# Kernel optimization log

Measured on AMD Instinct MI355X. Metric: run time of the kernel, lower is better.

The kernel has to match this reference:

```python
import jax
import jax.numpy as jnp
from jax import lax
import numpy as np

D_MODEL = 1024
BATCH = 8
SEQ = 2048
DEPTH = 2
DEC_BATCH = 32
DEC_SEQ = 8
PAST_LEN = 16384

N_MIXERS = 2
N_LAYERS_A = (DEPTH + 1) // 2
N_LAYERS_B = DEPTH // 2
EPS = 1e-6
L2_EPS = 1e-6

H_A = 8
DK_A = 128
DV_A = 128
WIDTH_A = H_A * DV_A
CONV_W = 4
CONV_DIM = H_A * (2 * DK_A + DV_A)
CHUNK = 64
W_IN_A = CONV_DIM + WIDTH_A + 2 * H_A

H_B = 8
DH_B = 128
DIL_GROUPS = ((128, 1), (512, 4), (2048, 16))
N_GROUPS = len(DIL_GROUPS)
WIDTH_B = H_B * DH_B
W_IN_B = 3 * N_GROUPS * WIDTH_B + WIDTH_B
ATTN_SCALE = DH_B ** -0.5


def rms_norm(x, g):
    xf = x.astype(jnp.float32)
    y = xf * lax.rsqrt(jnp.mean(xf * xf, axis=-1, keepdims=True) + EPS)
    return (y * g.astype(jnp.float32)).astype(x.dtype)


def l2_normalize(x):
    xf = x.astype(jnp.float32)
    return xf * lax.rsqrt(jnp.sum(xf * xf, axis=-1, keepdims=True) + L2_EPS)


def ada_modulate(x, c, norm_g, ada_w, ada_b):
    mod = jnp.einsum('bd,de->be', jax.nn.silu(c), ada_w) + ada_b
    shift, scale, gate = jnp.split(mod[:, None, :], 3, axis=-1)
    h = rms_norm(x, norm_g) * (1 + scale) + shift
    return h, gate


def causal_conv_silu(u, buf, w):
    L = u.shape[1]
    ext = jnp.concatenate([buf.astype(u.dtype), u], axis=1)
    y = ext[:, 0:L] * w[0]
    for i in range(1, CONV_W):
        y = y + ext[:, i:i + L] * w[i]
    return jax.nn.silu(y), ext[:, L:]


def gated_delta_rule(q, k, v, g, beta, S0):
    B, L, H, DK = q.shape
    DV = v.shape[-1]
    C = min(CHUNK, L)
    pad = (-L) % C
    if pad:
        pw = ((0, 0), (0, pad), (0, 0), (0, 0))
        q, k, v = jnp.pad(q, pw), jnp.pad(k, pw), jnp.pad(v, pw)
        g, beta = jnp.pad(g, pw[:3]), jnp.pad(beta, pw[:3])
    n = (L + pad) // C

    def blocks(t):
        t = t.reshape((B, n, C, H) + t.shape[3:])
        return jnp.moveaxis(t, (1, 3), (0, 2))

    qc, kc, vc, bc = blocks(q), blocks(k), blocks(v), blocks(beta)
    gc = jnp.cumsum(blocks(g), axis=-1)
    pos = jnp.arange(C)
    tril = pos[:, None] >= pos[None, :]
    strict = pos[:, None] > pos[None, :]
    diff = gc[..., :, None] - gc[..., None, :]
    decay = jnp.where(tril, jnp.exp(jnp.where(tril, diff, 0.0)), 0.0)
    kb = kc * bc[..., None]
    n_mat = jnp.where(strict, jnp.einsum('nbhik,nbhjk->nbhij', kb, kc) * decay, 0.0)
    a_mat = n_mat + jnp.eye(C, dtype=n_mat.dtype)
    rhs = jnp.concatenate([vc * bc[..., None], kb * jnp.exp(gc)[..., None]], axis=-1)
    sol = lax.linalg.triangular_solve(a_mat, rhs, left_side=True, lower=True, unit_diagonal=True)
    w_val, k_cum = sol[..., :DV], sol[..., DV:]
    qk = jnp.einsum('nbhik,nbhjk->nbhij', qc, kc) * decay
    q_dec = qc * jnp.exp(gc)[..., None]
    k_dec = kc * jnp.exp(gc[..., -1:] - gc)[..., None]
    g_tot = jnp.exp(gc[..., -1])

    def step(S, xs):
        w_c, kcum_c, qk_c, qdec_c, kdec_c, gtot_c = xs
        u = w_c - jnp.einsum('bhck,bhkv->bhcv', kcum_c, S)
        o = jnp.einsum('bhck,bhkv->bhcv', qdec_c, S) + jnp.einsum('bhij,bhjv->bhiv', qk_c, u)
        S = S * gtot_c[..., None, None] + jnp.einsum('bhck,bhcv->bhkv', kdec_c, u)
        return S, o

    S, o = lax.scan(step, S0, (w_val, k_cum, qk, q_dec, k_dec, g_tot))
    o = jnp.moveaxis(o, (0, 2), (1, 3)).reshape(B, n * C, H, DV)[:, :L]
    return o, S


def mixer_a(h, conv_buf, S0, w_in, conv_w, A_log, dt_bias, out_g, w_out):
    B, L, _ = h.shape
    proj = jnp.einsum('bld,de->ble', h, w_in)
    qkv = proj[..., :CONV_DIM]
    z = proj[..., CONV_DIM:CONV_DIM + WIDTH_A]
    a = proj[..., CONV_DIM + WIDTH_A:CONV_DIM + WIDTH_A + H_A]
    b = proj[..., CONV_DIM + WIDTH_A + H_A:]
    qkv, new_buf = causal_conv_silu(qkv, conv_buf, conv_w)
    q = l2_normalize(qkv[..., :H_A * DK_A].reshape(B, L, H_A, DK_A)) * (DK_A ** -0.5)
    k = l2_normalize(qkv[..., H_A * DK_A:2 * H_A * DK_A].reshape(B, L, H_A, DK_A))
    v = qkv[..., 2 * H_A * DK_A:].reshape(B, L, H_A, DV_A).astype(jnp.float32)
    g = -jnp.exp(A_log.astype(jnp.float32)) * jax.nn.softplus(a.astype(jnp.float32) + dt_bias.astype(jnp.float32))
    beta = jax.nn.sigmoid(b.astype(jnp.float32))
    o, S = gated_delta_rule(q, k, v, g, beta, S0.astype(jnp.float32))
    o = rms_norm(o, out_g).reshape(B, L, WIDTH_A) * jax.nn.silu(z.astype(jnp.float32))
    y = jnp.einsum('ble,ed->bld', o.astype(h.dtype), w_out)
    return y, new_buf, S


def dilated_attn_prompt(q, k, v, window, dil):
    B, S, H, Dh = q.shape
    n = window // dil
    Sd = S // dil
    blk = n
    nb = -(-Sd // blk)
    Sp = nb * blk

    def sub(t):
        t = t.reshape(B, Sd, dil, H, Dh).transpose(0, 2, 1, 3, 4)
        t = jnp.pad(t, ((0, 0), (0, 0), (0, Sp - Sd), (0, 0), (0, 0)))
        return t.reshape(B, dil, nb, blk, H, Dh)

    def with_prev(t):
        prev = jnp.pad(t, ((0, 0), (0, 0), (1, 0), (0, 0), (0, 0), (0, 0)))[:, :, :-1]
        return jnp.concatenate([prev, t], axis=3)

    qs = sub(q).astype(jnp.float32)
    kk = with_prev(sub(k)).astype(jnp.float32)
    vv = with_prev(sub(v)).astype(jnp.float32)
    s = jnp.einsum('brnqhe,brnkhe->brnhqk', qs, kk) * ATTN_SCALE
    qi = jnp.arange(nb)[:, None, None] * blk + jnp.arange(blk)[None, :, None]
    ki = jnp.arange(nb)[:, None, None] * blk - blk + jnp.arange(2 * blk)[None, None, :]
    rel = qi - ki
    valid = (rel >= 0) & (rel <= n) & (ki >= 0)
    s = jnp.where(valid[:, None], s, -jnp.inf)
    m = jnp.max(s, axis=-1, keepdims=True)
    p = jnp.exp(s - m)
    l = jnp.sum(p, axis=-1, keepdims=True)
    o = jnp.einsum('brnhqk,brnkhe->brnqhe', p / l, vv)
    lse = (m + jnp.log(l))[..., 0].transpose(0, 1, 2, 4, 3)
    o = o.reshape(B, dil, Sp, H, Dh)[:, :, :Sd].transpose(0, 2, 1, 3, 4).reshape(B, S, H, Dh)
    lse = lse.reshape(B, dil, Sp, H)[:, :, :Sd].transpose(0, 2, 1, 3).reshape(B, S, H)
    return o, lse


def dilated_attn_step(q, k, v, kv_buf, window, dil):
    Bd, L, H, Dh = q.shape
    n = window // dil
    Lbuf = kv_buf.shape[1]
    k_all = jnp.concatenate([kv_buf[:, :, 0].astype(k.dtype), k], axis=1)
    v_all = jnp.concatenate([kv_buf[:, :, 1].astype(v.dtype), v], axis=1)
    idx = Lbuf + jnp.arange(L)[:, None] - dil * jnp.arange(n + 1)[None, :]
    valid = idx >= 0
    idx = jnp.maximum(idx, 0)
    kg = k_all[:, idx].astype(jnp.float32)
    vg = v_all[:, idx].astype(jnp.float32)
    s = jnp.einsum('blhe,blmhe->blhm', q.astype(jnp.float32), kg) * ATTN_SCALE
    s = jnp.where(valid[:, None, :], s, -jnp.inf)
    m = jnp.max(s, axis=-1, keepdims=True)
    p = jnp.exp(s - m)
    l = jnp.sum(p, axis=-1, keepdims=True)
    o = jnp.einsum('blhm,blmhe->blhe', p / l, vg)
    lse = (m + jnp.log(l))[..., 0]
    return o, lse


def mixer_b(h, kv_bufs, w_in, w_out):
    B, L, _ = h.shape
    proj = jnp.einsum('bld,de->ble', h, w_in)
    qkv = proj[..., :3 * N_GROUPS * WIDTH_B].reshape(B, L, 3, N_GROUPS, H_B, DH_B)
    z = proj[..., 3 * N_GROUPS * WIDTH_B:]
    outs, lses, new_kv = [], [], []
    for gi, (window, dil) in enumerate(DIL_GROUPS):
        q, k, v = qkv[:, :, 0, gi], qkv[:, :, 1, gi], qkv[:, :, 2, gi]
        if kv_bufs is None:
            o, lse = dilated_attn_prompt(q, k, v, window, dil)
            keep = min(window, L)
            new_kv.append(jnp.stack([k[:, L - keep:], v[:, L - keep:]], axis=2))
        else:
            o, lse = dilated_attn_step(q, k, v, kv_bufs[gi], window, dil)
            new_kv.append(jnp.stack([k, v], axis=2))
        outs.append(o)
        lses.append(lse)
    wts = jax.nn.softmax(jnp.stack(lses, axis=0), axis=0)
    o = jnp.sum(wts[..., None] * jnp.stack(outs, axis=0), axis=0)
    o = o.reshape(B, L, WIDTH_B) * jax.nn.silu(z.astype(jnp.float32))
    y = jnp.einsum('ble,ed->bld', o.astype(h.dtype), w_out)
    return y, new_kv


def setup_inputs(seed: int = 0) -> dict:
    key = jax.random.key(seed)
    ks = jax.random.split(key, 24)
    f32 = jnp.float32
    n_buf = [min(w, PAST_LEN) for (w, _) in DIL_GROUPS]
    dt = jnp.exp(jax.random.uniform(ks[14], (N_LAYERS_A, H_A), f32) * (np.log(0.1) - np.log(0.001)) + np.log(0.001))
    return {
        'x_prompt': jax.random.normal(ks[0], (BATCH, SEQ, D_MODEL), f32),
        'x_sample': jax.random.normal(ks[1], (DEC_BATCH, DEC_SEQ, D_MODEL), f32),
        'state_delta': 0.1 * jax.random.normal(ks[2], (N_LAYERS_A, DEC_BATCH, H_A, DK_A, DV_A), f32),
        'state_conv': jax.random.normal(ks[3], (N_LAYERS_A, DEC_BATCH, CONV_W - 1, CONV_DIM), f32),
        'cache_kv_w128': jax.random.normal(ks[4], (N_LAYERS_B, DEC_BATCH, n_buf[0], 2, H_B, DH_B), f32),
        'cache_kv_w512': jax.random.normal(ks[5], (N_LAYERS_B, DEC_BATCH, n_buf[1], 2, H_B, DH_B), f32),
        'cache_kv_w2048': jax.random.normal(ks[6], (N_LAYERS_B, DEC_BATCH, n_buf[2], 2, H_B, DH_B), f32),
        'c_prompt': jax.random.normal(ks[7], (BATCH, D_MODEL), f32),
        'c_sample': jax.random.normal(ks[8], (DEC_BATCH, D_MODEL), f32),
        'norm_g': 1.0 + 0.02 * jax.random.normal(ks[9], (DEPTH, D_MODEL), f32),
        'ada_w': 0.5 * D_MODEL ** -0.5 * jax.random.normal(ks[10], (DEPTH, D_MODEL, 3 * D_MODEL), f32),
        'ada_b': 0.01 * jax.random.normal(ks[11], (DEPTH, 3 * D_MODEL), f32),
        'a_w_in': D_MODEL ** -0.5 * jax.random.normal(ks[12], (N_LAYERS_A, D_MODEL, W_IN_A), f32),
        'a_conv_w': CONV_W ** -0.5 * jax.random.normal(ks[13], (N_LAYERS_A, CONV_W, CONV_DIM), f32),
        'a_A_log': jnp.log(jax.random.uniform(ks[15], (N_LAYERS_A, H_A), f32, 1.0, 16.0)),
        'a_dt_bias': dt + jnp.log(-jnp.expm1(-dt)),
        'a_out_norm_g': 1.0 + 0.02 * jax.random.normal(ks[16], (N_LAYERS_A, DV_A), f32),
        'a_w_out': WIDTH_A ** -0.5 * jax.random.normal(ks[17], (N_LAYERS_A, WIDTH_A, D_MODEL), f32),
        'b_w_in': D_MODEL ** -0.5 * jax.random.normal(ks[18], (N_LAYERS_B, D_MODEL, W_IN_B), f32),
        'b_w_out': WIDTH_B ** -0.5 * jax.random.normal(ks[19], (N_LAYERS_B, WIDTH_B, D_MODEL), f32),
        'final_norm_g': 1.0 + 0.02 * jax.random.normal(ks[20], (D_MODEL,), f32),
    }


def reference(x_prompt, x_sample, state_delta, state_conv, cache_kv_w128, cache_kv_w512, cache_kv_w2048,
              c_prompt, c_sample, norm_g, ada_w, ada_b, a_w_in, a_conv_w, a_A_log, a_dt_bias, a_out_norm_g,
              a_w_out, b_w_in, b_w_out, final_norm_g):
    kv_caches = (cache_kv_w128, cache_kv_w512, cache_kv_w2048)
    xp, xs = x_prompt, x_sample
    bp = xp.shape[0]
    delta_p, delta_s, conv_p, conv_s = [], [], [], []
    kv_p = [[] for _ in DIL_GROUPS]
    kv_s = [[] for _ in DIL_GROUPS]
    for layer in range(DEPTH):
        hp, gate_p = ada_modulate(xp, c_prompt, norm_g[layer], ada_w[layer], ada_b[layer])
# ... rest of the reference not shown
```

## Files before the change

### kernel.hip

```cpp
#include <hip/hip_runtime.h>
#include <hip/hip_cooperative_groups.h>
#include <cstdio>
namespace cg = cooperative_groups;

#define LAS __attribute__((address_space(3)))
#define DI __device__ __forceinline__
typedef unsigned short bf16_t;
typedef short bf16x8 __attribute__((ext_vector_type(8)));
typedef short s16x4 __attribute__((ext_vector_type(4)));
typedef float f32x4 __attribute__((ext_vector_type(4)));
typedef float f32x2 __attribute__((ext_vector_type(2)));
typedef unsigned u32x4 __attribute__((ext_vector_type(4)));
typedef unsigned u32x2 __attribute__((ext_vector_type(2)));
typedef __bf16 bf16x2_t __attribute__((ext_vector_type(2)));

constexpr int DM = 1024, MP = 16384, MS = 256, MT = MP + MS;
constexpr int NCH = 2048 + 256;
constexpr float EPS = 1e-6f;
constexpr float QSCALE = 0.08838834764831845f * 1.4426950408889634f;
constexpr int LDS_BYTES = 151552;

constexpr size_t WS_WTA  = 0;
constexpr size_t WS_WTAO = WS_WTA  + (size_t)4096 * 1024 * 2;
constexpr size_t WS_WTB  = WS_WTAO + (size_t)1024 * 1024 * 2;
// ... 388 lines not shown
        }
    }
    __syncthreads();
    LAS float* red = (LAS float*)lds;
#pragma unroll
    for (int b = 0; b < 40; ++b) red[(ks * 40 + b) * 32 + col] = acc[b];
    __syncthreads();
    float* MOD = (float*)(p.ws + WS_MOD);
    for (int idx = tid; idx < 1280; idx += 512) {
        const int b = idx >> 5, c = idx & 31;
        float s = p.in[I_ADAB][l * 3072 + col0 + c];
#pragma unroll
        for (int k16 = 0; k16 < 16; ++k16) s += red[(k16 * 40 + b) * 32 + c];
        MOD[(size_t)(l * 40 + b) * 3072 + col0 + c] = s;
    }
}
struct TileRef { const float* src; bf16_t* dst; int pitch, k0, n0; };
DI TileRef tile_ref(const Params& p, int t) {
    TileRef r; int tt;
    if (t < 512) { r.src = p.in[I_AWIN]; r.dst = (bf16_t*)(p.ws + WS_WTA); r.pitch = 4112; tt = t; }
    else if (t < 640) { r.src = p.in[I_AWOUT]; r.dst = (bf16_t*)(p.ws + WS_WTAO); r.pitch = 1024; tt = t - 512; }
    else if (t < 1920) { r.src = p.in[I_BWIN]; r.dst = (bf16_t*)(p.ws + WS_WTB); r.pitch = 10240; tt = t - 640; }
    else { r.src = p.in[I_BWOUT]; r.dst = (bf16_t*)(p.ws + WS_WTBO); r.pitch = 1024; tt = t - 1920; }
    r.k0 = (tt & 15) * 64; r.n0 = (tt >> 4) * 128; return r;
}
DI void tile_load(const TileRef& r, int tid, f32x4 (&v)[4]) {
#pragma unroll
    for (int i = 0; i < 4; ++i) { const int kk = (tid >> 5) + 16 * i, nn = (tid & 31) * 4; v[i] = *(const f32x4*)(r.src + (size_t)(r.k0 + kk) * r.pitch + r.n0 + nn); }
}
DI void phase_prep(const Params& p, LAS unsigned char* lds) {
    const int bid = blockIdx.x, G = gridDim.x;
    for (int it = bid; it < 192; it += G) ada_item(p, lds, it);
    int t, tstep, tend;
    if (G == 256) { if (bid < 192) { t = bid * 7; tstep = 1; tend = t + 7; } else { t = 1344 + (bid - 192); tstep = 64; tend = 2048; } }
    else { t = bid; tstep = G; tend = 2048; }
    const int tid = TID();
    LAS float* T = (LAS float*)lds;
    f32x4 cur[4], nxt[4];
    TileRef rc, rn;
    if (t < tend) { rc = tile_ref(p, t); tile_load(rc, tid, cur); }
    for (; t < tend; t += tstep) {
        const int tn = t + tstep;
        if (tn < tend) { rn = tile_ref(p, tn); tile_load(rn, tid, nxt); }
        lds_sync();
#pragma unroll
        for (int i = 0; i < 4; ++i) { const int kk = (tid >> 5) + 16 * i, nn = (tid & 31) * 4;
            T[kk * 129 + nn] = cur[i][0]; T[kk * 129 + nn + 1] = cur[i][1]; T[kk * 129 + nn + 2] = cur[i][2]; T[kk * 129 + nn + 3] = cur[i][3]; }
        lds_sync();
#pragma unroll
        for (int q = 0; q < 2; ++q) {
            const int task = tid + 512 * q, nn = task >> 3, kc = task & 7;
            u32x4 w;
            w.x = pk2(T[(kc * 8 + 0) * 129 + nn], T[(kc * 8 + 1) * 129 + nn]); w.y = pk2(T[(kc * 8 + 2) * 129 + nn], T[(kc * 8 + 3) * 129 + nn]);
            w.z = pk2(T[(kc * 8 + 4) * 129 + nn], T[(kc * 8 + 5) * 129 + nn]); w.w = pk2(T[(kc * 8 + 6) * 129 + nn], T[(kc * 8 + 7) * 129 + nn]);
            *(u32x4*)(rc.dst + (size_t)(rc.n0 + nn) * 1024 + rc.k0 + kc * 8) = w;
        }
#pragma unroll
        for (int i = 0; i < 4; ++i) cur[i] = nxt[i];
        rc = rn;
    }
}

template <bool AB> DI void phase_norm(const Params& p, LAS unsigned char* lds, const float* xp, const float* xs, int layer) {
    const int tid = TID(), lane = tid & 63, wid = tid >> 6;
    LAS float* wab = (LAS float*)lds;
    if (AB) {
        for (int idx = tid; idx < 16384; idx += 512) { const int k = idx >> 4, j = idx & 15; wab[k * 20 + j] = p.in[I_AWIN][(size_t)k * 4112 + 4096 + j]; }
        __syncthreads();
// ... 70 lines not shown
        do_row(MP + r, va);
    }
}

DI void phase_norm1(const Params& p) {
    const int lane = TID() & 63, wid = TID() >> 6;
    const float* MODl = (const float*)(p.ws + WS_MOD) + (size_t)40 * 3072;
    const float* ng = p.in[I_NG] + 1024;
    const bf16_t* X1 = (const bf16_t*)(p.ws + WS_X1);
    bf16_t* ACT = (bf16_t*)(p.ws + WS_ACT);
    const int nw = gridDim.x * 8;
    float gsv[16], shv[16];
    auto ld_mod = [&](int b) {
        const float* mb = MODl + (size_t)b * 3072 + lane * 16;
#pragma unroll
        for (int q = 0; q < 4; ++q) { const f32x4 sc = *(const f32x4*)(mb + 1024 + q * 4), sh = *(const f32x4*)(mb + q * 4), g = *(const f32x4*)(ng + lane * 16 + q * 4);
#pragma unroll
            for (int e = 0; e < 4; ++e) { gsv[q * 4 + e] = g[e] * (1.f + sc[e]); shv[q * 4 + e] = sh[e]; } }
    };
    auto do_row = [&](int row, u32x4 a, u32x4 b) {
        float v[16] = {bflo(a.x), bfhi(a.x), bflo(a.y), bfhi(a.y), bflo(a.z), bfhi(a.z), bflo(a.w), bfhi(a.w), bflo(b.x), bfhi(b.x), bflo(b.y), bfhi(b.y), bflo(b.z), bfhi(b.z), bflo(b.w), bfhi(b.w)};
        float ss = 0.f;
#pragma unroll
        for (int i = 0; i < 16; ++i) ss += v[i] * v[i];
        ss = wave_sum(ss);
        const float rstd = rsqrtf(ss * (1.f / 1024.f) + EPS);
#pragma unroll
        for (int i = 0; i < 16; ++i) v[i] = v[i] * rstd * gsv[i] + shv[i];
        u32x4 w0, w1;
        w0.x = pk2(v[0], v[1]); w0.y = pk2(v[2], v[3]); w0.z = pk2(v[4], v[5]); w0.w = pk2(v[6], v[7]);
        w1.x = pk2(v[8], v[9]); w1.y = pk2(v[10], v[11]); w1.z = pk2(v[12], v[13]); w1.w = pk2(v[14], v[15]);
        u32x4* d = (u32x4*)(ACT + (size_t)row * 1024 + lane * 16); d[0] = w0; d[1] = w1;
    };
    const int chunk0 = gridDim.x == 256 ? ((int)(blockIdx.x & 7) * 256 + (int)(blockIdx.x >> 3) * 8 + wid) : (int)blockIdx.x * 8 + wid;
    for (int chunk = chunk0; chunk < MP / 8; chunk += nw) {
        const int r0 = chunk * 8;
        ld_mod(r0 >> 11);
#pragma unroll 1
        for (int h4 = 0; h4 < 2; ++h4) {
            u32x4 r[8];
#pragma unroll
            for (int j = 0; j < 4; ++j) { const u32x4* src = (const u32x4*)(X1 + (size_t)(r0 + 4 * h4 + j) * 1024 + lane * 16); r[2 * j] = src[0]; r[2 * j + 1] = src[1]; }
            pin8(r);
#pragma unroll
            for (int j = 0; j < 4; ++j) do_row(r0 + 4 * h4 + j, r[2 * j], r[2 * j + 1]);
        }
    }
    for (int rr = blockIdx.x * 8 + wid; rr < MS; rr += nw) {
        ld_mod(8 + (rr >> 3));
        const u32x4* src = (const u32x4*)(X1 + (size_t)(MP + rr) * 1024 + lane * 16);
        const u32x4 a = src[0], b = src[1];
        do_row(MP + rr, a, b);
    }
}

constexpr int PQ = 0, PK = 17408, PT = 34816, PR = 53248, PN = 118784, PG = 136192;
DI void prep_item(const Params& p, LAS unsigned char* lds, int ci) {
    const int tid = TID(), lane = tid & 63, wid = tid >> 6;
    const bf16_t* P0 = (const bf16_t*)(p.ws + WS_P0);
    const float* GB = (const float*)(p.ws + WS_GB);
    int h, row0, nvalid, nprev; const float* sconv = nullptr;
    if (ci < 2048) { const int bh = ci >> 5, n = ci & 31; h = bh & 7; row0 = (bh >> 3) * 2048 + n * 64; nvalid = 64; nprev = n * 64; }
    else { const int sb = (ci - 2048) >> 3; h = (ci - 2048) & 7; row0 = MP + sb * 8; nvalid = 8; nprev = 0; sconv = p.in[I_SC] + (size_t)sb * 3 * 3072; }
    LAS float* sg = (LAS float*)(lds + PG);
    LAS float* cw = (LAS float*)(lds + PG + 1024);
    const int i = tid >> 3, sub = tid & 7;
    lds_sync();
    u32x4 raw[4][3][2];
#pragma unroll
    for (int t = 0; t < 4; ++t) {
        const int rel = i - 3 + t;
#pragma unroll
        for (int sct = 0; sct < 3; ++sct) {
            const int ch = sct * 1024 + h * 128 + sub * 16;
            raw[t][sct][0] = (u32x4){0u, 0u, 0u, 0u}; raw[t][sct][1] = (u32x4){0u, 0u, 0u, 0u};
            if (i < nvalid) {
                if (rel >= 0 || nprev > 0) {
                    const u32x4* src = (const u32x4*)(P0 + (size_t)(row0 + rel) * 4096 + ch);
                    raw[t][sct][0] = src[0]; raw[t][sct][1] = src[1];
                } else if (sconv) {
                    const f32x4* src = (const f32x4*)(sconv + (size_t)(3 + rel) * 3072 + ch);
                    const f32x4 a = src[0], b = src[1], c = src[2], d = src[3];
                    raw[t][sct][0] = (u32x4){pk2(a[0], a[1]), pk2(a[2], a[3]), pk2(b[0], b[1]), pk2(b[2], b[3])};
                    raw[t][sct][1] = (u32x4){pk2(c[0], c[1]), pk2(c[2], c[3]), pk2(d[0], d[1]), pk2(d[2], d[3])};
                }
            }
// ... 102 lines not shown
#pragma unroll
        for (int i = 1; i < 64; ++i) {
            const float r = rn;
            if (i + 1 < 64) {
                rn = R[(i + 1) * 256];
#pragma unroll
                for (int j4 = 0; j4 < (i + 4) / 4; ++j4) nb[(i + 1) & 1][j4] = *(const LAS f32x4*)(Nm + (i + 1) * 68 + j4 * 4);
            }
            float a0 = 0.f, a1 = 0.f, a2 = 0.f, a3 = 0.f;
#pragma unroll
            for (int j4 = 0; j4 < (i + 3) / 4; ++j4) {
                const f32x4 nv = nb[i & 1][j4];
                if (j4 * 4 + 0 < i) a0 += nv[0] * x[j4 * 4 + 0];
                if (j4 * 4 + 1 < i) a1 += nv[1] * x[j4 * 4 + 1];
                if (j4 * 4 + 2 < i) a2 += nv[2] * x[j4 * 4 + 2];
                if (j4 * 4 + 3 < i) a3 += nv[3] * x[j4 * 4 + 3];
            }
            x[i] = r - ((a0 + a1) + (a2 + a3));
            asm volatile("" ::: "memory");
        }
        if (tid < 128) {
            u32x4* d = (u32x4*)((bf16_t*)(p.ws + WS_WV) + (size_t)ci * 8192 + tid * 64);
#pragma unroll
            for (int q = 0; q < 8; ++q) { u32x4 w; w.x = pk2(x[q * 8], x[q * 8 + 1]); w.y = pk2(x[q * 8 + 2], x[q * 8 + 3]); w.z = pk2(x[q * 8 + 4], x[q * 8 + 5]); w.w = pk2(x[q * 8 + 6], x[q * 8 + 7]); d[q] = w; }
        } else {
            bf16_t* d = (bf16_t*)(p.ws + WS_KC) + (size_t)ci * 8192 + (tid - 128);
#pragma unroll
            for (int i = 0; i < 64; ++i) d[i * 128] = (bf16_t)(pk2(x[i], 0.f) & 0xffffu);
        }
    } else {
        bf16_t* d = (bf16_t*)(p.ws + WS_KDT) + (size_t)ci * 8192;
#pragma unroll
        for (int q = 0; q < 4; ++q) { const int idx = (tid - 256) + q * 256, r = idx >> 3, c8 = idx & 7; *(u32x4*)(d + r * 64 + c8 * 8) = *(const LAS u32x4*)(lds + PT + r * 144 + c8 * 16); }
    }
}
DI void phase_dprep(const Params& p, LAS unsigned char* lds) { for (int ci = blockIdx.x; ci < NCH; ci += gridDim.x) prep_item(p, lds, ci); }

constexpr int SKC = 0, SQD = 17408, SKD = 34816, SQK = 53248, SST = 62464, SUT = 71168;
DI void scan_item(const Params& p, LAS unsigned char* lds, int item) {
    const int tid = TID(), lane = tid & 63, wid = tid >> 6, r16 = lane & 15, fq = lane >> 4;
    int ch0, nch, rowbase, h, dvs, nvalid; const float* S0 = nullptr; float* Sout;
    if (item < 256) { const int bh = item >> 2; dvs = item & 3; h = bh & 7; ch0 = bh * 32; nch = 32; rowbase = (bh >> 3) * 2048; nvalid = 64; Sout = p.out + O_DP + (size_t)bh * 16384; }
    else { const int it = item - 256, sbh = it >> 2; dvs = it & 3; h = sbh & 7; ch0 = 2048 + sbh; nch = 1; rowbase = MP + (sbh >> 3) * 8; nvalid = 8;
           S0 = p.in[I_SD] + (size_t)sbh * 16384; Sout = p.out + O_DS + (size_t)sbh * 16384; }
    const int dvoff = dvs * 32;
    const int dk0 = wid * 16;
    f32x4 accS[2];
#pragma unroll
    for (int vt = 0; vt < 2; ++vt)
#pragma unroll
        for (int r = 0; r < 4; ++r) accS[vt][r] = S0 ? S0[(size_t)(dk0 + 4 * fq + r) * 128 + dvoff + vt * 16 + r16] : 0.f;
    const bf16_t* gKC = (const bf16_t*)(p.ws + WS_KC); const bf16_t* gQD = (const bf16_t*)(p.ws + WS_QD);
    const bf16_t* gKD = (const bf16_t*)(p.ws + WS_KDT); const bf16_t* gQK = (const bf16_t*)(p.ws + WS_QK);
    const bf16_t* gWV = (const bf16_t*)(p.ws + WS_WV); const float* gGT = (const float*)(p.ws + WS_GT);
    bf16_t* O0 = (bf16_t*)(p.ws + WS_O0);
    u32x4 st[7];
    auto issue = [&](int ci) {
        const u32x4* a = (const u32x4*)(gKC + (size_t)ci * 8192); const u32x4* b = (const u32x4*)(gQD + (size_t)ci * 8192);
        const u32x4* c = (const u32x4*)(gKD + (size_t)ci * 8192); const u32x4* d = (const u32x4*)(gQK + (size_t)ci * 4096);
        st[0] = a[tid]; st[1] = a[tid + 512]; st[2] = b[tid]; st[3] = b[tid + 512]; st[4] = c[tid]; st[5] = c[tid + 512]; st[6] = d[tid];
    };
    auto commit = [&]() {
#pragma unroll
        for (int l = 0; l < 2; ++l) { const int idx = tid + 512 * l;
            *(LAS u32x4*)(lds + SKC + (idx >> 4) * 272 + (idx & 15) * 16) = st[l];
            *(LAS u32x4*)(lds + SQD + (idx >> 4) * 272 + (idx & 15) * 16) = st[2 + l];
// ... 64 lines not shown
    } else {
        for (int it = bid; it < 256 + 1024; it += G) scan_item(p, lds, it);
    }
}

DI void phase_gate0(const Params& p) {
    const int lane = TID() & 63, wid = TID() >> 6;
    const bf16_t* O0 = (const bf16_t*)(p.ws + WS_O0); const bf16_t* P0 = (const bf16_t*)(p.ws + WS_P0); bf16_t* ACT = (bf16_t*)(p.ws + WS_ACT);
    const float* og = p.in[I_AOG] + (lane & 7) * 16;
    const int nw = gridDim.x * 8;
    auto ld_row = [&](int row, u32x4 (&r)[4]) {
        const u32x4* so = (const u32x4*)(O0 + (size_t)row * 1024 + lane * 16); const u32x4* sz = (const u32x4*)(P0 + (size_t)row * 4096 + 3072 + lane * 16);
        r[0] = so[0]; r[1] = so[1]; r[2] = sz[0]; r[3] = sz[1];
    };
    auto do_row = [&](int row, const u32x4 (&r)[4]) {
        float o[16], z[16];
#pragma unroll
        for (int q = 0; q < 2; ++q) { const u32x4 a = r[q], b = r[2 + q];
            o[q * 8] = bflo(a.x); o[q * 8 + 1] = bfhi(a.x); o[q * 8 + 2] = bflo(a.y); o[q * 8 + 3] = bfhi(a.y); o[q * 8 + 4] = bflo(a.z); o[q * 8 + 5] = bfhi(a.z); o[q * 8 + 6] = bflo(a.w); o[q * 8 + 7] = bfhi(a.w);
            z[q * 8] = bflo(b.x); z[q * 8 + 1] = bfhi(b.x); z[q * 8 + 2] = bflo(b.y); z[q * 8 + 3] = bfhi(b.y); z[q * 8 + 4] = bflo(b.z); z[q * 8 + 5] = bfhi(b.z); z[q * 8 + 6] = bflo(b.w); z[q * 8 + 7] = bfhi(b.w); }
        float ss = 0.f;
#pragma unroll
        for (int j = 0; j < 16; ++j) ss += o[j] * o[j];
        ss += dpp_f<0xB1>(ss); ss += dpp_f<0x4E>(ss); ss += dpp_f<0x141>(ss);
        const float rstd = rsqrtf(ss * (1.f / 128.f) + EPS);
        float rr[16];
#pragma unroll
        for (int j = 0; j < 16; ++j) rr[j] = o[j] * rstd * og[j] * siluf(z[j]);
        u32x4 w0, w1;
        w0.x = pk2(rr[0], rr[1]); w0.y = pk2(rr[2], rr[3]); w0.z = pk2(rr[4], rr[5]); w0.w = pk2(rr[6], rr[7]);
        w1.x = pk2(rr[8], rr[9]); w1.y = pk2(rr[10], rr[11]); w1.z = pk2(rr[12], rr[13]); w1.w = pk2(rr[14], rr[15]);
        u32x4* d = (u32x4*)(ACT + (size_t)row * 1024 + lane * 16); d[0] = w0; d[1] = w1;
    };
    const int chunk0 = gridDim.x == 256 ? ((int)(blockIdx.x & 7) * 256 + (int)(blockIdx.x >> 3) * 8 + wid) : (int)blockIdx.x * 8 + wid;
    for (int chunk = chunk0; chunk < MP / 8; chunk += nw) {
#pragma unroll 1
        for (int h4 = 0; h4 < 2; ++h4) {
            u32x4 ra[4], rb[4], rc[4], rd[4];
            const int row = chunk * 8 + 4 * h4;
            ld_row(row, ra); ld_row(row + 1, rb); ld_row(row + 2, rc); ld_row(row + 3, rd); pin4x4x4x4(ra, rb, rc, rd);
            do_row(row, ra); do_row(row + 1, rb); do_row(row + 2, rc); do_row(row + 3, rd);
        }
    }
    for (int r = blockIdx.x * 8 + wid; r < MS; r += nw) { u32x4 ra[4]; ld_row(MP + r, ra); do_row(MP + r, ra); }
}

constexpr int AK = 0, AV = 73984;
struct AttnPre { u32x4 k[8]; u32x4 v[8]; bf16x8 q[4]; };
struct AttnIt { int g, b, h, r, j0, d, Sd; };
DI AttnIt attn_decode(int item) {
    AttnIt a; const int x = item & 15; a.h = (item >> 4) & 7; a.b = (item >> 7) & 7; a.g = item >> 10;
    const int dshift = a.g * 2; a.d = 1 << dshift; a.Sd = 2048 >> dshift; const int nqb = a.Sd >> 7;
    a.r = x / nqb; a.j0 = (x % nqb) * 128; return a;
}
DI void attn_issue(const Params& p, int item, AttnPre& pre) {
    const int tid = TID(), lane = tid & 63, wid = tid >> 6, r16 = lane & 15, fq = lane >> 4;
    const AttnIt a = attn_decode(item);
    const bf16_t* base = (const bf16_t*)(p.ws + WS_P1) + (size_t)a.b * 2048 * 10240 + a.g * 1024 + a.h * 128;
    const size_t rstride = (size_t)a.d * 10240;
    const bf16_t* kbase = base + (long)((a.j0 - 128) * a.d + a.r) * 10240;
    const int kg = tid >> 4, ec = tid & 15;
    if (a.j0 != 0) {
#pragma unroll
        for (int k = 0; k < 8; ++k) { const int idx = tid + 512 * k; pre.k[k] = *(const u32x4*)(kbase + (size_t)(idx >> 4) * rstride + 3072 + (idx & 15) * 8); }
#pragma unroll
        for (int i = 0; i < 8; ++i) pre.v[i] = *(const u32x4*)(kbase + (size_t)(kg * 8 + i) * rstride + 6144 + ec * 8);
    } else {
#pragma unroll
        for (int k = 0; k < 4; ++k) pre.k[k] = (u32x4){0u, 0u, 0u, 0u};
#pragma unroll
        for (int k = 4; k < 8; ++k) { const int idx = tid + 512 * k; pre.k[k] = *(const u32x4*)(kbase + (size_t)(idx >> 4) * rstride + 3072 + (idx & 15) * 8); }
#pragma unroll
        for (int i = 0; i < 8; ++i) { pre.v[i] = (u32x4){0u, 0u, 0u, 0u}; if (tid >= 256) pre.v[i] = *(const u32x4*)(kbase + (size_t)(kg * 8 + i) * rstride + 6144 + ec * 8); }
    }
    const int qtok = (a.j0 + 16 * wid + r16) * a.d + a.r;
#pragma unroll
    for (int ks = 0; ks < 4; ++ks) pre.q[ks] = *(const bf16x8*)(base + (size_t)qtok * 10240 + ks * 32 + fq * 8);
// ... 57 lines not shown
    f32x4 o[8];
#pragma unroll
    for (int et = 0; et < 8; ++et) o[et] = (f32x4){0.f, 0.f, 0.f, 0.f};
    const LAS unsigned char* vbase = lds + AV + r16 * 560 + (16 * wid + 4 * fq) * 2;
#pragma unroll
    for (int tp = 0; tp < 5; ++tp) {
        u32x4 pb; pb.x = pk2(s[2 * tp][0], s[2 * tp][1]); pb.y = pk2(s[2 * tp][2], s[2 * tp][3]); pb.z = pk2(s[2 * tp + 1][0], s[2 * tp + 1][1]); pb.w = pk2(s[2 * tp + 1][2], s[2 * tp + 1][3]);
        const bf16x8 pf = __builtin_bit_cast(bf16x8, pb);
        u32x4 vv[8];
#pragma unroll
        for (int et = 0; et < 8; ++et) {
            const LAS unsigned char* vp = vbase + et * (16 * 560) + tp * 64;
            const u32x2 va = *(const LAS u32x2*)vp, vb = *(const LAS u32x2*)(vp + 32);
            vv[et] = (u32x4){va.x, va.y, vb.x, vb.y};
        }
        pin8(vv);
#pragma unroll
        for (int et = 0; et < 8; ++et) o[et] = mfma16(__builtin_bit_cast(bf16x8, vv[et]), pf, o[et]);
    }
    const float il = 1.f / l;
    const size_t orow = (size_t)b * 2048 + qtok;
    bf16_t* og = (bf16_t*)(p.ws + WS_OG) + ((size_t)g * MT + orow) * 1024 + h * 128;
#pragma unroll
    for (int et = 0; et < 8; ++et) { u32x2 w; w.x = pk2(o[et][0] * il, o[et][1] * il); w.y = pk2(o[et][2] * il, o[et][3] * il); *(u32x2*)(og + 16 * et + 4 * fq) = w; }
    if (fq == 0) ((float*)(p.ws + WS_LSE))[((size_t)g * MT + orow) * 8 + h] = 0.6931471805599453f * (m + log2f(l));
}
DI void attn_prompt_all(const Params& p, LAS unsigned char* lds) {
    const int tid = TID();
    lds_sync();
    if (tid < 256) *(LAS u32x4*)(lds + AK + (256 + (tid >> 4)) * 272 + (tid & 15) * 16) = (u32x4){0u, 0u, 0u, 0u};
    else { const int t2 = tid - 256; *(LAS u32x4*)(lds + AV + (t2 >> 1) * 560 + (256 + (t2 & 1) * 8) * 2) = (u32x4){0u, 0u, 0u, 0u}; }
    AttnPre pre;
    const int bid = blockIdx.x, G = gridDim.x, nround = G == 256 ? 12 : (3072 - bid + G - 1) / G;
    auto item_of = [&](int i) { const int idx = i * 2 + (bid >> 7); return G == 256 ? ((((idx >> 3) * 8 + (bid & 7)) * 8 + (idx & 7)) * 16 + ((bid >> 3) & 15)) : bid + i * G; };
    if (nround > 0) attn_issue(p, item_of(0), pre);
    for (int i = 0; i < nround; ++i) {
        const int it = item_of(i);
        lds_sync();
        attn_commit(lds, pre, p, it);
        bf16x8 qf[4];
#pragma unroll
        for (int ks = 0; ks < 4; ++ks) qf[ks] = pre.q[ks];
        if (i + 1 < nround) attn_issue(p, item_of(i + 1), pre);
        lds_sync();
        attn_compute(p, lds, it, qf);
    }
    lds_sync();
}
DI void attn_sample_item(const Params& p, LAS unsigned char* lds, int witem) {
    const int lane = TID() & 63, wid = TID() >> 6;
    const int h = witem & 7, l = (witem >> 3) & 7, bg = witem >> 6, g = bg % 3, b = bg / 3;
    const int d = 1 << (2 * g), Lbuf = 128 << (2 * g);
    const float* cache = p.in[I_C128 + g] + (size_t)b * Lbuf * 2048;
    const float* fresh = p.out + (g == 0 ? O_KVS0 : (g == 1 ? O_KVS1 : O_KVS2)) + (size_t)b * 8 * 2048;
    const int row = MP + b * 8 + l;
    const bf16_t* qp = (const bf16_t*)(p.ws + WS_P1) + (size_t)row * 10240 + g * 1024 + h * 128;
    LAS float* sc = (LAS float*)lds + wid * 136;
    const int sub = lane & 15, kq = lane >> 4;
    float q[8];
    { const u32x2 a = *(const u32x2*)(qp + sub * 4), c = *(const u32x2*)(qp + 64 + sub * 4);
      q[0] = bflo(a.x); q[1] = bfhi(a.x); q[2] = bflo(a.y); q[3] = bfhi(a.y); q[4] = bflo(c.x); q[5] = bfhi(c.x); q[6] = bflo(c.y); q[7] = bfhi(c.y); }
#pragma unroll 1
    for (int bt = 0; bt < 4; ++bt) {
        f32x4 ka[8], kb[8];
#pragma unroll
        for (int u = 0; u < 8; ++u) {
            const int mk = (bt * 8 + u) * 4 + kq, idx = Lbuf + l - d * mk;
// ... 70 lines not shown
    const int nw = gridDim.x * 8, hd = lane >> 3;
    auto ld_row = [&](int row, u32x4 (&r)[8], float (&ls)[3]) {
#pragma unroll
        for (int g = 0; g < 3; ++g) { const u32x4* so = (const u32x4*)(OG + ((size_t)g * MT + row) * 1024 + lane * 16); r[2 * g] = so[0]; r[2 * g + 1] = so[1]; ls[g] = LSE[((size_t)g * MT + row) * 8 + hd]; }
        const u32x4* sz = (const u32x4*)(P1 + (size_t)row * 10240 + 9216 + lane * 16); r[6] = sz[0]; r[7] = sz[1];
    };
    auto do_row = [&](int row, const u32x4 (&r)[8], const float (&ls)[3]) {
        const float mx = fmaxf(ls[0], fmaxf(ls[1], ls[2]));
        float w[3] = {__expf(ls[0] - mx), __expf(ls[1] - mx), __expf(ls[2] - mx)};
        const float iw = 1.f / (w[0] + w[1] + w[2]);
        float acc[16];
#pragma unroll
        for (int j = 0; j < 16; ++j) acc[j] = 0.f;
#pragma unroll
        for (int g = 0; g < 3; ++g) {
            const float wg = w[g] * iw;
#pragma unroll
            for (int q = 0; q < 2; ++q) { const u32x4 a = r[2 * g + q];
                acc[q * 8] += wg * bflo(a.x); acc[q * 8 + 1] += wg * bfhi(a.x); acc[q * 8 + 2] += wg * bflo(a.y); acc[q * 8 + 3] += wg * bfhi(a.y);
                acc[q * 8 + 4] += wg * bflo(a.z); acc[q * 8 + 5] += wg * bfhi(a.z); acc[q * 8 + 6] += wg * bflo(a.w); acc[q * 8 + 7] += wg * bfhi(a.w); }
        }
        float z[16];
#pragma unroll
        for (int q = 0; q < 2; ++q) { const u32x4 b = r[6 + q];
            z[q * 8] = bflo(b.x); z[q * 8 + 1] = bfhi(b.x); z[q * 8 + 2] = bflo(b.y); z[q * 8 + 3] = bfhi(b.y); z[q * 8 + 4] = bflo(b.z); z[q * 8 + 5] = bfhi(b.z); z[q * 8 + 6] = bflo(b.w); z[q * 8 + 7] = bfhi(b.w); }
        float rr[16];
#pragma unroll
        for (int j = 0; j < 16; ++j) rr[j] = acc[j] * siluf(z[j]);
        u32x4 w0, w1;
        w0.x = pk2(rr[0], rr[1]); w0.y = pk2(rr[2], rr[3]); w0.z = pk2(rr[4], rr[5]); w0.w = pk2(rr[6], rr[7]);
        w1.x = pk2(rr[8], rr[9]); w1.y = pk2(rr[10], rr[11]); w1.z = pk2(rr[12], rr[13]); w1.w = pk2(rr[14], rr[15]);
        u32x4* d = (u32x4*)(ACT + (size_t)row * 1024 + lane * 16); d[0] = w0; d[1] = w1;
    };
    const int chunk0 = gridDim.x == 256 ? ((int)(blockIdx.x & 7) * 256 + (int)(blockIdx.x >> 3) * 8 + wid) : (int)blockIdx.x * 8 + wid;
    for (int chunk = chunk0; chunk < MP / 8; chunk += nw) {
#pragma unroll 1
        for (int h2 = 0; h2 < 4; ++h2) {
            u32x4 ra[8], rb[8]; float la[3], lb[3];
            const int row = chunk * 8 + 2 * h2;
            ld_row(row, ra, la); ld_row(row + 1, rb, lb); pin8x8(ra, rb);
            do_row(row, ra, la); do_row(row + 1, rb, lb);
        }
    }
    for (int r = blockIdx.x * 8 + wid; r < MS; r += nw) { u32x4 ra[8]; float la[3]; ld_row(MP + r, ra, la); do_row(MP + r, ra, la); }
}

DI void phase_final(const Params& p) {
    const int lane = TID() & 63, wid = TID() >> 6;
    const float* fg = p.in[I_FNG];
    const int nw = gridDim.x * 8;
    auto ld_row = [&](int row, f32x4 (&v)[4]) {
        const float* x = p.out + (size_t)row * 1024;
#pragma unroll
        for (int i = 0; i < 4; ++i) v[i] = *(const f32x4*)(x + lane * 4 + 256 * i);
    };
    f32x4 gg[4];
#pragma unroll
    for (int i = 0; i < 4; ++i) gg[i] = *(const f32x4*)(fg + lane * 4 + 256 * i);
    auto do_row = [&](int row, const f32x4 (&v)[4]) {
        float* x = p.out + (size_t)row * 1024;
        float ss = 0.f;
#pragma unroll
        for (int i = 0; i < 4; ++i) ss += v[i][0] * v[i][0] + v[i][1] * v[i][1] + v[i][2] * v[i][2] + v[i][3] * v[i][3];
        ss = wave_sum(ss);
        const float rstd = rsqrtf(ss * (1.f / 1024.f) + EPS);
#pragma unroll
        for (int i = 0; i < 4; ++i) *(f32x4*)(x + lane * 4 + 256 * i) = v[i] * rstd * gg[i];
    };
    const int chunk0 = gridDim.x == 256 ? ((int)(blockIdx.x & 7) * 256 + (int)(blockIdx.x >> 3) * 8 + wid) : (int)blockIdx.x * 8 + wid;
    for (int chunk = chunk0; chunk < MP / 8; chunk += nw) {
#pragma unroll 1
        for (int h4 = 0; h4 < 2; ++h4) {
            f32x4 va[4], vb[4], vc[4], vd[4];
            const int row = chunk * 8 + 4 * h4;
            ld_row(row, va); ld_row(row + 1, vb); ld_row(row + 2, vc); ld_row(row + 3, vd); pin4x4x4x4(va, vb, vc, vd);
            do_row(row, va); do_row(row + 1, vb); do_row(row + 2, vc); do_row(row + 3, vd);
        }
    }
    for (int r = blockIdx.x * 8 + wid; r < MS; r += nw) { f32x4 va[4]; ld_row(MP + r, va); do_row(MP + r, va); }
}

#define XB_TMO      128
#define XB_XCNT(j)  (256  + 64 * (j))
#define XB_XSUB(j)  (1280 + 64 * (j))
#define XB_XGEN(j)  (2304 + 64 * (j))
#define XB_TOP      3328
#define XB_TOPGEN   3392
#define XCD_BAR_WORDS 3456
#define XB_SPIN_CAP (1u << 20)
DI unsigned xb_ld(unsigned* p)              { return __hip_atomic_load(p, __ATOMIC_RELAXED, __HIP_MEMORY_SCOPE_AGENT); }
DI unsigned xb_add(unsigned* p, unsigned v) { return __hip_atomic_fetch_add(p, v, __ATOMIC_RELAXED, __HIP_MEMORY_SCOPE_AGENT); }
DI unsigned xb_xcc_id() { return (unsigned)__builtin_amdgcn_s_getreg((3 << 11) | 20) & 0xFu; }
#define XB_SPIN(cond, bar) do { unsigned _sp = 0; while (cond) { __builtin_amdgcn_s_sleep(1); \
    if ((++_sp & 255u) == 0u) { if (xb_ld(&(bar)[XB_TMO])) break; if (_sp > XB_SPIN_CAP) { atomicAdd(&(bar)[XB_TMO], 1u); break; } } } } while (0)
struct XcdBarrier { unsigned* bar; unsigned x; volatile LAS unsigned* st; };
DI XcdBarrier xcd_barrier_post(unsigned* bar, volatile LAS unsigned* st) {
    XcdBarrier b; b.bar = bar; b.x = xb_xcc_id(); b.st = st;
    if (threadIdx.x == 0) (void)xb_add(&bar[XB_XCNT(b.x)], 1u);
    return b;
}
DI void xcd_barrier_complete(unsigned* bar, unsigned x, unsigned& nloc, unsigned& nx) {
    const unsigned G = gridDim.x * gridDim.y * gridDim.z;
    unsigned sum, cnt, mine, sp = 0u;
    for (;;) {
        sum = 0u; cnt = 0u; mine = 0u;
#pragma unroll
        for (unsigned j = 0; j < 16; ++j) { const unsigned c = xb_ld(&bar[XB_XCNT(j)]); sum += c; cnt += (c > 0u) ? 1u : 0u; mine = (j == x) ? c : mine; }
        if (sum == G) break;
        __builtin_amdgcn_s_sleep(1);
        if ((++sp & 255u) == 0u) { if (xb_ld(&bar[XB_TMO])) break; if (sp > XB_SPIN_CAP) { atomicAdd(&bar[XB_TMO], 1u); break; } }
    }
    nloc = mine > 0u ? mine : 1u; nx = cnt > 0u ? cnt : 1u;
// ... 124 lines not shown
```

Before: 1.439 ms.

## Move layer-B weight transposes into the DeltaNet prep phase and simplify row mapping

The prep phase now converts only the layer-A weight tiles to transposed bf16, while the layer-B input and output projection weights are converted by idle waves inside the DeltaNet prep items using a new per-wave transpose task. The aim is to shorten the serial prep phase by overlapping weight conversion with work that leaves waves underused. The row-wise norm phases also drop the XCD-aware chunk mapping in favour of a plain strided row loop, and the attention item order is reshuffled. Uncoalesced strided reads in the new transpose and the loss of XCD locality could offset the gains.

```diff
diff --git a/kernel.hip b/kernel.hip
--- a/kernel.hip
+++ b/kernel.hip
@@ -444,8 +444,8 @@
     const int bid = blockIdx.x, G = gridDim.x;
     for (int it = bid; it < 192; it += G) ada_item(p, lds, it);
     int t, tstep, tend;
-    if (G == 256) { if (bid < 192) { t = bid * 7; tstep = 1; tend = t + 7; } else { t = 1344 + (bid - 192); tstep = 64; tend = 2048; } }
-    else { t = bid; tstep = G; tend = 2048; }
+    if (G == 256) { if (bid < 192) { t = bid * 2; tstep = 1; tend = t + 2; } else { t = 384 + (bid - 192); tstep = 64; tend = 640; } }
+    else { t = bid; tstep = G; tend = 640; }
     const int tid = TID();
     LAS float* T = (LAS float*)lds;
     f32x4 cur[4], nxt[4];
@@ -582,8 +582,7 @@
         w1.x = pk2(v[8], v[9]); w1.y = pk2(v[10], v[11]); w1.z = pk2(v[12], v[13]); w1.w = pk2(v[14], v[15]);
         u32x4* d = (u32x4*)(ACT + (size_t)row * 1024 + lane * 16); d[0] = w0; d[1] = w1;
     };
-    const int chunk0 = gridDim.x == 256 ? ((int)(blockIdx.x & 7) * 256 + (int)(blockIdx.x >> 3) * 8 + wid) : (int)blockIdx.x * 8 + wid;
-    for (int chunk = chunk0; chunk < MP / 8; chunk += nw) {
+    for (int chunk = blockIdx.x * 8 + wid; chunk < MP / 8; chunk += nw) {
         const int r0 = chunk * 8;
         ld_mod(r0 >> 11);
 #pragma unroll 1
@@ -602,6 +601,22 @@
         const u32x4 a = src[0], b = src[1];
         do_row(MP + rr, a, b);
     }
+}
+
+constexpr int WT_TASKS = 5120 + 512;
+DI void wt_task(const Params& p, int t, int lane) {
+    const float* src; bf16_t* dst; int pitch;
+    if (t < 5120) { src = p.in[I_BWIN]; dst = (bf16_t*)(p.ws + WS_WTB); pitch = 10240; }
+    else { src = p.in[I_BWOUT]; dst = (bf16_t*)(p.ws + WS_WTBO); pitch = 1024; t -= 5120; }
+    const int k0 = (t & 31) * 32, n = (t >> 5) * 64 + lane;
+    const float* sp = src + (size_t)k0 * pitch + n;
+    f32x4 v[8];
+#pragma unroll
+    for (int q = 0; q < 8; ++q) { v[q][0] = sp[(size_t)(4 * q) * pitch]; v[q][1] = sp[(size_t)(4 * q + 1) * pitch]; v[q][2] = sp[(size_t)(4 * q + 2) * pitch]; v[q][3] = sp[(size_t)(4 * q + 3) * pitch]; }
+    pin8(v);
+    u32x4* dp = (u32x4*)(dst + (size_t)n * 1024 + k0);
+#pragma unroll
+    for (int q = 0; q < 4; ++q) { u32x4 w; w.x = pk2(v[2 * q][0], v[2 * q][1]); w.y = pk2(v[2 * q][2], v[2 * q][3]); w.z = pk2(v[2 * q + 1][0], v[2 * q + 1][1]); w.w = pk2(v[2 * q + 1][2], v[2 * q + 1][3]); dp[q] = w; }
 }
 
 constexpr int PQ = 0, PK = 17408, PT = 34816, PR = 53248, PN = 118784, PG = 136192;
@@ -770,6 +785,8 @@
         bf16_t* d = (bf16_t*)(p.ws + WS_KDT) + (size_t)ci * 8192;
 #pragma unroll
         for (int q = 0; q < 4; ++q) { const int idx = (tid - 256) + q * 256, r = idx >> 3, c8 = idx & 7; *(u32x4*)(d + r * 64 + c8 * 8) = *(const LAS u32x4*)(lds + PT + r * 144 + c8 * 16); }
+        const int wtask = ci * 4 + (wid - 4);
+        if (wtask < WT_TASKS) wt_task(p, wtask, lane);
     }
 }
 DI void phase_dprep(const Params& p, LAS unsigned char* lds) { for (int ci = blockIdx.x; ci < NCH; ci += gridDim.x) prep_item(p, lds, ci); }
@@ -900,17 +917,12 @@
         w1.x = pk2(rr[8], rr[9]); w1.y = pk2(rr[10], rr[11]); w1.z = pk2(rr[12], rr[13]); w1.w = pk2(rr[14], rr[15]);
         u32x4* d = (u32x4*)(ACT + (size_t)row * 1024 + lane * 16); d[0] = w0; d[1] = w1;
     };
-    const int chunk0 = gridDim.x == 256 ? ((int)(blockIdx.x & 7) * 256 + (int)(blockIdx.x >> 3) * 8 + wid) : (int)blockIdx.x * 8 + wid;
-    for (int chunk = chunk0; chunk < MP / 8; chunk += nw) {
-#pragma unroll 1
-        for (int h4 = 0; h4 < 2; ++h4) {
-            u32x4 ra[4], rb[4], rc[4], rd[4];
-            const int row = chunk * 8 + 4 * h4;
-            ld_row(row, ra); ld_row(row + 1, rb); ld_row(row + 2, rc); ld_row(row + 3, rd); pin4x4x4x4(ra, rb, rc, rd);
-            do_row(row, ra); do_row(row + 1, rb); do_row(row + 2, rc); do_row(row + 3, rd);
-        }
-    }
-    for (int r = blockIdx.x * 8 + wid; r < MS; r += nw) { u32x4 ra[4]; ld_row(MP + r, ra); do_row(MP + r, ra); }
+    for (int row = blockIdx.x * 8 + wid; row < MT; row += 4 * nw) {
+        u32x4 ra[4], rb[4], rc[4], rd[4];
+        const int r1 = row + nw, r2 = row + 2 * nw, r3 = row + 3 * nw;
+        if (r3 < MT) { ld_row(row, ra); ld_row(r1, rb); ld_row(r2, rc); ld_row(r3, rd); pin4x4x4x4(ra, rb, rc, rd); do_row(row, ra); do_row(r1, rb); do_row(r2, rc); do_row(r3, rd); }
+        else { ld_row(row, ra); do_row(row, ra); if (r1 < MT) { ld_row(r1, rb); do_row(r1, rb); } if (r2 < MT) { ld_row(r2, rc); do_row(r2, rc); } }
+    }
 }
 
 constexpr int AK = 0, AV = 73984;
@@ -1034,7 +1046,7 @@
     else { const int t2 = tid - 256; *(LAS u32x4*)(lds + AV + (t2 >> 1) * 560 + (256 + (t2 & 1) * 8) * 2) = (u32x4){0u, 0u, 0u, 0u}; }
     AttnPre pre;
     const int bid = blockIdx.x, G = gridDim.x, nround = G == 256 ? 12 : (3072 - bid + G - 1) / G;
-    auto item_of = [&](int i) { const int idx = i * 2 + (bid >> 7); return G == 256 ? ((((idx >> 3) * 8 + (bid & 7)) * 8 + (idx & 7)) * 16 + ((bid >> 3) & 15)) : bid + i * G; };
+    auto item_of = [&](int i) { return G == 256 ? ((i * 16 + (bid & 7) * 2 + (bid >> 7)) * 16 + ((bid >> 3) & 15)) : bid + i * G; };
     if (nround > 0) attn_issue(p, item_of(0), pre);
     for (int i = 0; i < nround; ++i) {
         const int it = item_of(i);
@@ -1171,17 +1183,14 @@
         w1.x = pk2(rr[8], rr[9]); w1.y = pk2(rr[10], rr[11]); w1.z = pk2(rr[12], rr[13]); w1.w = pk2(rr[14], rr[15]);
         u32x4* d = (u32x4*)(ACT + (size_t)row * 1024 + lane * 16); d[0] = w0; d[1] = w1;
     };
-    const int chunk0 = gridDim.x == 256 ? ((int)(blockIdx.x & 7) * 256 + (int)(blockIdx.x >> 3) * 8 + wid) : (int)blockIdx.x * 8 + wid;
-    for (int chunk = chunk0; chunk < MP / 8; chunk += nw) {
-#pragma unroll 1
-        for (int h2 = 0; h2 < 4; ++h2) {
-            u32x4 ra[8], rb[8]; float la[3], lb[3];
-            const int row = chunk * 8 + 2 * h2;
-            ld_row(row, ra, la); ld_row(row + 1, rb, lb); pin8x8(ra, rb);
-            do_row(row, ra, la); do_row(row + 1, rb, lb);
-        }
-    }
-    for (int r = blockIdx.x * 8 + wid; r < MS; r += nw) { u32x4 ra[8]; float la[3]; ld_row(MP + r, ra, la); do_row(MP + r, ra, la); }
+    for (int row = blockIdx.x * 8 + wid; row < MT; row += 2 * nw) {
+        u32x4 ra[8], rb[8]; float la[3], lb[3];
+        const int rowb = row + nw;
+        ld_row(row, ra, la);
+        if (rowb < MT) { ld_row(rowb, rb, lb); pin8x8(ra, rb); }
+        do_row(row, ra, la);
+        if (rowb < MT) do_row(rowb, rb, lb);
+    }
 }
 
 DI void phase_final(const Params& p) {
@@ -1206,17 +1215,12 @@
 #pragma unroll
         for (int i = 0; i < 4; ++i) *(f32x4*)(x + lane * 4 + 256 * i) = v[i] * rstd * gg[i];
     };
-    const int chunk0 = gridDim.x == 256 ? ((int)(blockIdx.x & 7) * 256 + (int)(blockIdx.x >> 3) * 8 + wid) : (int)blockIdx.x * 8 + wid;
-    for (int chunk = chunk0; chunk < MP / 8; chunk += nw) {
-#pragma unroll 1
-        for (int h4 = 0; h4 < 2; ++h4) {
-            f32x4 va[4], vb[4], vc[4], vd[4];
-            const int row = chunk * 8 + 4 * h4;
-            ld_row(row, va); ld_row(row + 1, vb); ld_row(row + 2, vc); ld_row(row + 3, vd); pin4x4x4x4(va, vb, vc, vd);
-            do_row(row, va); do_row(row + 1, vb); do_row(row + 2, vc); do_row(row + 3, vd);
-        }
-    }
-    for (int r = blockIdx.x * 8 + wid; r < MS; r += nw) { f32x4 va[4]; ld_row(MP + r, va); do_row(MP + r, va); }
+    for (int row = blockIdx.x * 8 + wid; row < MT; row += 4 * nw) {
+        f32x4 va[4], vb[4], vc[4], vd[4];
+        const int r1 = row + nw, r2 = row + 2 * nw, r3 = row + 3 * nw;
+        if (r3 < MT) { ld_row(row, va); ld_row(r1, vb); ld_row(r2, vc); ld_row(r3, vd); pin4x4x4x4(va, vb, vc, vd); do_row(row, va); do_row(r1, vb); do_row(r2, vc); do_row(r3, vd); }
+        else { ld_row(row, va); do_row(row, va); if (r1 < MT) { ld_row(r1, vb); do_row(r1, vb); } if (r2 < MT) { ld_row(r2, vc); do_row(r2, vc); } }
+    }
 }
 
 #define XB_TMO      128
```

Result: no change. 1.420 ms (-1.3%).
